# Optimization experiments

Measured on AMD Instinct MI355X. Metric: run time of the kernel, lower is better.

The kernel has to match this reference:

```python
import jax, jax.numpy as jnp
from jax import lax

D_MODEL = 1024
BATCH = 8
SEQ = 4096
DEPTH = 2
DEC_BATCH = 32
DEC_SEQ = 16
PAST_LEN = 4096

CHUNK = 64
N_MIXERS = 2
N_ATT_LAYERS = (DEPTH + 1) // 2
N_MLP_LAYERS = DEPTH // 2
N_HEADS = 8
QK_NOPE_DIM = 128
QK_ROPE_DIM = 64
V_HEAD_DIM = 128
Q_LORA_RANK = 384
KV_LORA_RANK = 256
ROPE_THETA = 10000.0
Q_BLOCK = 128
SGU_CHUNK = 128
SGU_WIDTH = D_MODEL
SGU_GROUPS = 8
SGU_GROUP_DIM = SGU_WIDTH // SGU_GROUPS
D_FF = 4 * D_MODEL
EPS = 1e-6


def rmsnorm(x, g):
    xf = x.astype(jnp.float32)
    y = xf * lax.rsqrt(jnp.mean(xf * xf, axis=-1, keepdims=True) + EPS)
    return (y * g.astype(jnp.float32)).astype(x.dtype)


def rope(x, pos):
    half = QK_ROPE_DIM // 2
    inv = 1.0 / (ROPE_THETA ** (jnp.arange(half, dtype=jnp.float32) / half))
    ang = pos.astype(jnp.float32)[:, None] * inv[None, :]
    shape = (1, pos.shape[0]) + (1,) * (x.ndim - 3) + (half,)
    cos = jnp.cos(ang).reshape(shape)
    sin = jnp.sin(ang).reshape(shape)
    xf = x.astype(jnp.float32)
    x1, x2 = xf[..., :half], xf[..., half:]
    return jnp.concatenate([x1 * cos - x2 * sin, x2 * cos + x1 * sin], axis=-1).astype(x.dtype)


def ada_modulation(c, w, b):
    m = jax.nn.silu(c) @ w + b
    return jnp.split(m, 6, axis=-1)


def modulated_norm(x, g, shift, scale):
    return rmsnorm(x, g) * (1 + scale[:, None, :]) + shift[:, None, :]


def mla_project(h, pos, p):
    w_in, g_qa, g_kva, w_q_up, g_qn, g_qr, g_kr = p['w_in'], p['g_qa'], p['g_kva'], p['w_q_up'], p['g_qn'], p['g_qr'], p['g_kr']
    B, T, _ = h.shape
    a = h @ w_in
    cq, ckv, kr = jnp.split(a, [Q_LORA_RANK, Q_LORA_RANK + KV_LORA_RANK], axis=-1)
    cq = rmsnorm(cq, g_qa)
    ckv = rmsnorm(ckv, g_kva)
    q = (cq @ w_q_up).reshape(B, T, N_HEADS, QK_NOPE_DIM + QK_ROPE_DIM)
    qn = rmsnorm(q[..., :QK_NOPE_DIM], g_qn)
    qr = rope(rmsnorm(q[..., QK_NOPE_DIM:], g_qr), pos)
    kr = rope(rmsnorm(kr, g_kr), pos)
    return qn, qr, ckv, kr


def mla_keys(ckv, w_uk, g_kn):
    return rmsnorm(jnp.einsum('bkl,lhd->bkhd', ckv, w_uk), g_kn)


def mla_attend(qn, qr, kn, kr, ckv, q_pos, k_pos):
    scale = (QK_NOPE_DIM + QK_ROPE_DIM) ** -0.5
    s = jnp.einsum('bqhd,bkhd->bhqk', qn, kn) + jnp.einsum('bqhr,bkr->bhqk', qr, kr)
    s = s.astype(jnp.float32) * scale
    visible = (k_pos[None, :] // CHUNK) <= (q_pos[:, None] // CHUNK)
    s = jnp.where(visible[None, None], s, jnp.finfo(jnp.float32).min)
    pr = jax.nn.softmax(s, axis=-1).astype(ckv.dtype)
    return jnp.einsum('bhqk,bkl->bqhl', pr, ckv)


def mla_out(o_lat, w_uv, w_o):
    B, T = o_lat.shape[:2]
    o = jnp.einsum('bqhl,lhd->bqhd', o_lat, w_uv).reshape(B, T, N_HEADS * V_HEAD_DIM)
    return o @ w_o


def mla_prompt_mixer(h, pos, p):
    qn, qr, ckv, kr = mla_project(h, pos, p)
    kn = mla_keys(ckv, p['w_uk'], p['g_kn'])
    B, T = h.shape[:2]
    nb = T // Q_BLOCK
    qn_b = qn.reshape(B, nb, Q_BLOCK, N_HEADS, QK_NOPE_DIM).swapaxes(0, 1)
    qr_b = qr.reshape(B, nb, Q_BLOCK, N_HEADS, QK_ROPE_DIM).swapaxes(0, 1)
    pos_b = pos.reshape(nb, Q_BLOCK)
    o = lax.map(lambda a: mla_attend(a[0], a[1], kn, kr, ckv, a[2], pos), (qn_b, qr_b, pos_b))
    o = o.swapaxes(0, 1).reshape(B, T, N_HEADS, KV_LORA_RANK)
    return mla_out(o, p['w_uv'], p['w_o']), ckv, kr


def mla_sample_mixer(h, pos, past_ckv, past_kpe, p):
    qn, qr, ckv_new, kr_new = mla_project(h, pos, p)
    ckv_all = jnp.concatenate([past_ckv, ckv_new], axis=1)
    kr_all = jnp.concatenate([past_kpe, kr_new], axis=1)
    kn = mla_keys(ckv_all, p['w_uk'], p['g_kn'])
    k_pos = jnp.arange(ckv_all.shape[1])
    o = mla_attend(qn, qr, kn, kr_all, ckv_all, pos, k_pos)
    return mla_out(o, p['w_uv'], p['w_o']), ckv_new, kr_new


def sgu_mix(u, v, w_s, b_s, idx):
    ii = jnp.arange(SGU_CHUNK)
    mask = (ii[None, :] // CHUNK) <= (ii[:, None] // CHUNK)
    w = jnp.where(mask[None], w_s, 0)
    w = w[:, idx[:, None], idx[None, :]]
    bias = b_s[:, idx].T[None, None, :, :, None]
    mixed = jnp.einsum('gij,bnjgc->bnigc', w, v) + bias
    return u * mixed


def chunk_mlp_mixer(h, idx, p):
    B, T, _ = h.shape
    Tc = idx.shape[0]
    n = T // Tc
    z = jax.nn.gelu(h @ p['w_in'])
    u, v = jnp.split(z, 2, axis=-1)
    v = rmsnorm(v, p['g_v'])
    shp = (B, n, Tc, SGU_GROUPS, SGU_GROUP_DIM)
    g = sgu_mix(u.reshape(shp), v.reshape(shp), p['w_s'], p['b_s'], idx).reshape(B, T, SGU_WIDTH)
    return g @ p['w_o'], v


def sq_relu_ffn(h, w1, w2):
    return jnp.square(jax.nn.relu(h @ w1)) @ w2


def setup_inputs(seed: int = 0) -> dict:
    key = jax.random.key(seed)
    ks = iter(jax.random.split(key, 48))

    def nrm(shape, scale):
        return jax.random.normal(next(ks), shape, jnp.float32) * scale

    def gain(shape):
        return 1.0 + nrm(shape, 0.05)

    NA, NB = N_ATT_LAYERS, N_MLP_LAYERS
    return {
        'x_prompt': nrm((BATCH, SEQ, D_MODEL), 1.0),
        'x_sample': nrm((DEC_BATCH, DEC_SEQ, D_MODEL), 1.0),
        'cache_ckv': nrm((NA, DEC_BATCH, PAST_LEN, KV_LORA_RANK), 1.0),
        'cache_kpe': nrm((NA, DEC_BATCH, PAST_LEN, QK_ROPE_DIM), 1.0),
        'c_prompt': nrm((BATCH, D_MODEL), 1.0),
        'c_sample': nrm((DEC_BATCH, D_MODEL), 1.0),
        'ada_w': nrm((DEPTH, D_MODEL, 6 * D_MODEL), 0.5 * D_MODEL ** -0.5),
        'ada_b': nrm((DEPTH, 6 * D_MODEL), 0.02),
        'norm1_g': gain((DEPTH, D_MODEL)),
        'norm2_g': gain((DEPTH, D_MODEL)),
        'ffn_w1': nrm((DEPTH, D_MODEL, D_FF), D_MODEL ** -0.5),
        'ffn_w2': nrm((DEPTH, D_FF, D_MODEL), D_FF ** -0.5),
        'mla_w_in': nrm((NA, D_MODEL, Q_LORA_RANK + KV_LORA_RANK + QK_ROPE_DIM), D_MODEL ** -0.5),
        'mla_g_qa': gain((NA, Q_LORA_RANK)),
        'mla_g_kva': gain((NA, KV_LORA_RANK)),
        'mla_w_q_up': nrm((NA, Q_LORA_RANK, N_HEADS * (QK_NOPE_DIM + QK_ROPE_DIM)), Q_LORA_RANK ** -0.5),
        'mla_w_uk': nrm((NA, KV_LORA_RANK, N_HEADS, QK_NOPE_DIM), KV_LORA_RANK ** -0.5),
        'mla_w_uv': nrm((NA, KV_LORA_RANK, N_HEADS, V_HEAD_DIM), KV_LORA_RANK ** -0.5),
        'mla_g_qn': gain((NA, QK_NOPE_DIM)),
        'mla_g_qr': gain((NA, QK_ROPE_DIM)),
        'mla_g_kn': gain((NA, QK_NOPE_DIM)),
        'mla_g_kr': gain((NA, QK_ROPE_DIM)),
        'mla_w_o': nrm((NA, N_HEADS * V_HEAD_DIM, D_MODEL), (N_HEADS * V_HEAD_DIM) ** -0.5),
        'cm_w_in': nrm((NB, D_MODEL, 2 * SGU_WIDTH), D_MODEL ** -0.5),
        'cm_g_v': gain((NB, SGU_WIDTH)),
        'cm_w_s': nrm((NB, SGU_GROUPS, SGU_CHUNK, SGU_CHUNK), SGU_CHUNK ** -0.5),
        'cm_b_s': gain((NB, SGU_GROUPS, SGU_CHUNK)),
        'cm_w_o': nrm((NB, SGU_WIDTH, D_MODEL), SGU_WIDTH ** -0.5),
    }


def reference(x_prompt, x_sample, cache_ckv, cache_kpe, c_prompt, c_sample,
              ada_w, ada_b, norm1_g, norm2_g, ffn_w1, ffn_w2,
              mla_w_in, mla_g_qa, mla_g_kva, mla_w_q_up, mla_w_uk, mla_w_uv,
              mla_g_qn, mla_g_qr, mla_g_kn, mla_g_kr, mla_w_o,
              cm_w_in, cm_g_v, cm_w_s, cm_b_s, cm_w_o):
    seq_p = x_prompt.shape[1]
    seq_s = x_sample.shape[1]
    past = cache_ckv.shape[2]
    pos_p = jnp.arange(seq_p)
    pos_s = past + jnp.arange(seq_s)
    idx_p = jnp.arange(SGU_CHUNK)
    idx_s = (past + jnp.arange(seq_s)) % SGU_CHUNK

    x_p, x_s = x_prompt, x_sample
    ckv_p_l, kpe_p_l, ckv_s_l, kpe_s_l, v_s_l = [], [], [], [], []
    for i in range(DEPTH):
        sh1_p, sc1_p, gt1_p, sh2_p, sc2_p, gt2_p = ada_modulation(c_prompt, ada_w[i], ada_b[i])
        sh1_s, sc1_s, gt1_s, sh2_s, sc2_s, gt2_s = ada_modulation(c_sample, ada_w[i], ada_b[i])
        h_p = modulated_norm(x_p, norm1_g[i], sh1_p, sc1_p)
        h_s = modulated_norm(x_s, norm1_g[i], sh1_s, sc1_s)
        if i % N_MIXERS == 0:
            a = i // N_MIXERS
            p = {'w_in': mla_w_in[a], 'g_qa': mla_g_qa[a], 'g_kva': mla_g_kva[a], 'w_q_up': mla_w_q_up[a],
                 'w_uk': mla_w_uk[a], 'w_uv': mla_w_uv[a], 'g_qn': mla_g_qn[a], 'g_qr': mla_g_qr[a],
                 'g_kn': mla_g_kn[a], 'g_kr': mla_g_kr[a], 'w_o': mla_w_o[a]}
            m_p, ckv_p, kpe_p = mla_prompt_mixer(h_p, pos_p, p)
            m_s, ckv_s, kpe_s = mla_sample_mixer(h_s, pos_s, cache_ckv[a], cache_kpe[a], p)
            ckv_p_l.append(ckv_p)
            kpe_p_l.append(kpe_p)
            ckv_s_l.append(ckv_s)
            kpe_s_l.append(kpe_s)
        else:
            b = i // N_MIXERS
            p = {'w_in': cm_w_in[b], 'g_v': cm_g_v[b], 'w_s': cm_w_s[b], 'b_s': cm_b_s[b], 'w_o': cm_w_o[b]}
            m_p, _ = chunk_mlp_mixer(h_p, idx_p, p)
            m_s, v_s = chunk_mlp_mixer(h_s, idx_s, p)
            v_s_l.append(v_s)
        x_p = x_p + gt1_p[:, None, :] * m_p
        x_s = x_s + gt1_s[:, None, :] * m_s
        f_p = sq_relu_ffn(modulated_norm(x_p, norm2_g[i], sh2_p, sc2_p), ffn_w1[i], ffn_w2[i])
        f_s = sq_relu_ffn(modulated_norm(x_s, norm2_g[i], sh2_s, sc2_s), ffn_w1[i], ffn_w2[i])
        x_p = x_p + gt2_p[:, None, :] * f_p
        x_s = x_s + gt2_s[:, None, :] * f_s

    return (x_p, x_s, jnp.stack(ckv_p_l), jnp.stack(kpe_p_l), jnp.stack(ckv_s_l), jnp.stack(kpe_s_l), jnp.stack(v_s_l))
```

## Files before the change

kernel.hip:

```cpp
#include <hip/hip_runtime.h>
#include <hip/hip_cooperative_groups.h>
#include <cstdio>
#include <cstdint>
namespace cg = cooperative_groups;

#define LAS __attribute__((address_space(3)))
typedef unsigned short bf16_t;
typedef short bf16x8 __attribute__((ext_vector_type(8)));
typedef short s16x4 __attribute__((ext_vector_type(4)));
typedef float f32x4 __attribute__((ext_vector_type(4)));
typedef float f32x2 __attribute__((ext_vector_type(2)));
typedef float f32x16 __attribute__((ext_vector_type(16)));
typedef unsigned u32x4 __attribute__((ext_vector_type(4)));
typedef unsigned u32x2 __attribute__((ext_vector_type(2)));

constexpr int DM = 1024, NB_P = 8, SEQ = 4096, NB_S = 32, DSEQ = 16, PAST = 4096;
constexpr int MP = NB_P * SEQ;
constexpr int MS = NB_S * DSEQ;
constexpr int MT = MP + MS;
constexpr int NSEQ = NB_P + NB_S;
constexpr int NH = 8, DNOPE = 128, DROPE = 64, DV = 128, QLORA = 384, KVLORA = 256, DFF = 4096;
constexpr int NCACHE = NB_S * PAST;
constexpr int MKN = MT + NCACHE;
constexpr int VTP = 33536;
// ... 229 lines not shown
#pragma unroll
                for (int bj = 0; bj < 2; ++bj)
#pragma unroll
                    for (int n = 0; n < 2; ++n) *(f32x4*)(rowp + bj * 128 + n * 16) = acc[ai][bj][m][n]; }
    }
};
struct EpiPart {
    static constexpr bool PERM = false, AFTER_DRAIN = false;
    float* P;
    __device__ __forceinline__ void operator()(const AccT& acc, const pg8::Unit& u, int wr, int wc, int fr, int fq) const {
        asm volatile("" : "+v"(fr), "+v"(fq));
        const int row0 = u.pm * 256 + wr * 64 + fr, col0 = u.pn * 256 + wc * 32 + 4 * fq;
        float* O = P + (size_t)u.pk * MS * DM;
#pragma unroll
        for (int ai = 0; ai < 2; ++ai)
#pragma unroll
            for (int m = 0; m < 4; ++m) { float* rowp = O + (size_t)(row0 + ai * 128 + m * 16) * DM + col0;
#pragma unroll
                for (int bj = 0; bj < 2; ++bj)
#pragma unroll
                    for (int n = 0; n < 2; ++n) *(f32x4*)(rowp + bj * 128 + n * 16) = acc[ai][bj][m][n]; }
    }
};
struct EpiResid {
    static constexpr bool PERM = false, AFTER_DRAIN = false;
    const float* xp; float* out; const float* gate;
    __device__ __forceinline__ void operator()(const AccT& acc, const pg8::Unit& u, int wr, int wc, int fr, int fq) const {
        asm volatile("" : "+v"(fr), "+v"(fq));
        const int row0 = u.pm * 256 + wr * 64 + fr, col0 = u.pn * 256 + wc * 32 + 4 * fq;
        const float* gp = gate + (size_t)(u.pm >> 4) * 6144 + col0;
        f32x4 gv[2][2];
#pragma unroll
        for (int bj = 0; bj < 2; ++bj)
#pragma unroll
            for (int n = 0; n < 2; ++n) gv[bj][n] = *(const f32x4*)(gp + bj * 128 + n * 16);
#pragma unroll
        for (int ai = 0; ai < 2; ++ai) {
            f32x4 xv[4][2][2];
#pragma unroll
            for (int m = 0; m < 4; ++m) { const float* xr = xp + (size_t)(row0 + ai * 128 + m * 16) * DM + col0;
#pragma unroll
                for (int bj = 0; bj < 2; ++bj)
#pragma unroll
                    for (int n = 0; n < 2; ++n) xv[m][bj][n] = *(const f32x4*)(xr + bj * 128 + n * 16); }
#pragma unroll
            for (int m = 0; m < 4; ++m) { float* op = out + (size_t)(row0 + ai * 128 + m * 16) * DM + col0;
#pragma unroll
                for (int bj = 0; bj < 2; ++bj)
#pragma unroll
                    for (int n = 0; n < 2; ++n) *(f32x4*)(op + bj * 128 + n * 16) = xv[m][bj][n] + gv[bj][n] * acc[ai][bj][m][n]; }
        }
    }
};
template <int ACT> struct EpiBf16 {
    static constexpr bool PERM = true, AFTER_DRAIN = false;
    bf16_t* O; int ldc;
    __device__ __forceinline__ void operator()(const AccT& acc, const pg8::Unit& u, int wr, int wc, int fr, int fq) const {
        asm volatile("" : "+v"(fr), "+v"(fq));
        const int row0 = u.pm * 256 + wr * 64 + fr, col0 = u.pn * 256 + wc * 32 + 8 * fq;
#pragma unroll
        for (int ai = 0; ai < 2; ++ai)
#pragma unroll
            for (int m = 0; m < 4; ++m) { bf16_t* rowp = O + (size_t)(row0 + ai * 128 + m * 16) * ldc + col0;
#pragma unroll
                for (int bj = 0; bj < 2; ++bj) { f32x4 v0 = acc[ai][bj][m][0], v1 = acc[ai][bj][m][1];
                    if (ACT == 1) {
#pragma unroll
                        for (int j = 0; j < 4; ++j) { const float a = fmaxf(v0[j], 0.f), b = fmaxf(v1[j], 0.f); v0[j] = a * a; v1[j] = b * b; } }
                    if (ACT == 2) {
#pragma unroll
                        for (int j = 0; j < 4; ++j) { v0[j] = gelu_tanh(v0[j]); v1[j] = gelu_tanh(v1[j]); } }
                    u32x4 w; w.x = cvt_pk_bf16(v0[0], v0[1]); w.y = cvt_pk_bf16(v0[2], v0[3]); w.z = cvt_pk_bf16(v1[0], v1[1]); w.w = cvt_pk_bf16(v1[2], v1[3]);
                    *(u32x4*)(rowp + bj * 128) = w; } }
    }
};
struct EpiVT {
    static constexpr bool PERM = true, AFTER_DRAIN = false;
    bf16_t* VT; float* SSV;
    __device__ __forceinline__ void operator()(const AccT& acc, const pg8::Unit& u, int wr, int wc, int fr, int fq) const {
        asm volatile("" : "+v"(fr), "+v"(fq));
        const int row0 = u.pm * 256 + wr * 64 + fr, col0 = u.pn * 256 + wc * 32 + 8 * fq;
        float s[2][2][4];
#pragma unroll
        for (int bj = 0; bj < 2; ++bj)
#pragma unroll
            for (int n = 0; n < 2; ++n)
#pragma unroll
                for (int j = 0; j < 4; ++j) s[bj][n][j] = 0.f;
#pragma unroll
        for (int ai = 0; ai < 2; ++ai)
#pragma unroll
            for (int m = 0; m < 4; ++m) { bf16_t* rowp = VT + (size_t)(row0 + ai * 128 + m * 16) * VTP + col0;
#pragma unroll
                for (int bj = 0; bj < 2; ++bj) { f32x4 v0 = acc[ai][bj][m][0], v1 = acc[ai][bj][m][1];
#pragma unroll
                    for (int j = 0; j < 4; ++j) { v0[j] = gelu_tanh(v0[j]); v1[j] = gelu_tanh(v1[j]); s[bj][0][j] += v0[j] * v0[j]; s[bj][1][j] += v1[j] * v1[j]; }
                    u32x4 w; w.x = cvt_pk_bf16(v0[0], v0[1]); w.y = cvt_pk_bf16(v0[2], v0[3]); w.z = cvt_pk_bf16(v1[0], v1[1]); w.w = cvt_pk_bf16(v1[2], v1[3]);
                    *(u32x4*)(rowp + bj * 128) = w; } }
        float* sp = SSV + (size_t)(u.pm * 2 + wr) * VTP + col0;
#pragma unroll
        for (int bj = 0; bj < 2; ++bj)
#pragma unroll
            for (int n = 0; n < 2; ++n) { f32x4 t;
#pragma unroll
                for (int j = 0; j < 4; ++j) { float x = s[bj][n][j]; x += swz_xor<1>(x); x += swz_xor<2>(x); x += swz_xor<4>(x); x += swz_xor<8>(x); t[j] = x; }
                if (fr == 0) *(f32x4*)(sp + bj * 128 + n * 4) = t; }
// ... 109 lines not shown
        *(u32x4*)(WT + (size_t)(drow + n) * K + k0 + 8 * c) = o; }
    LDS_WAIT(); asm volatile("" ::: "memory");
}
__device__ __forceinline__ void transpose_item(const float* W, int K, int N, bf16_t* WT, int item, bool qperm, LAS float* scr, int lane) {
    const int nblk = N / 32, kb = item / nblk, nb = item % nblk, n0 = 32 * nb;
    int drow = n0;
    if (qperm) { const int h = n0 / 192, e = n0 % 192; drow = (e < 128) ? h * 128 + e : 1024 + (h >> 2) * 256 + 128 * ((e - 128) >> 5) + 32 * (h & 3); }
    transpose_block(W, K, N, WT, 64 * kb, n0, drow, scr, lane);
}
__device__ __forceinline__ void ada_item(Frame& F, int item) {
    LOCAL_IDS();
    const int layer = item / 96, col0 = (item % 96) * 64, w = wave;
    LAS float* slab = (LAS float*)F.lds + w * 2560;
    const float* W = F.in[6] + (size_t)layer * 1024 * 6144;
    float acc[40];
#pragma unroll
    for (int b = 0; b < 40; ++b) acc[b] = 0.f;
    for (int hh = 0; hh < 2; ++hh) {
        const int kbase = 128 * w + 64 * hh;
#pragma unroll 8
        for (int b = 0; b < 40; ++b) { const float c = (b < NB_P ? F.in[4] + b * DM : F.in[5] + (b - NB_P) * DM)[kbase + lane];
            slab[lane * 40 + b] = c * __builtin_amdgcn_rcpf(1.f + __expf(-c)); }
        LDS_WAIT(); asm volatile("" ::: "memory");
        for (int kk = 0; kk < 64; ++kk) { const float wv = W[(size_t)(kbase + kk) * 6144 + col0 + lane];
#pragma unroll
            for (int b4 = 0; b4 < 10; ++b4) { const f32x4 s = *(const LAS f32x4*)(slab + kk * 40 + 4 * b4);
                acc[4 * b4 + 0] += s[0] * wv; acc[4 * b4 + 1] += s[1] * wv; acc[4 * b4 + 2] += s[2] * wv; acc[4 * b4 + 3] += s[3] * wv; } }
        LDS_WAIT(); asm volatile("" ::: "memory");
    }
    __syncthreads();
    LAS float* red = (LAS float*)F.lds;
#pragma unroll
    for (int b = 0; b < 40; ++b) red[(w * 40 + b) * 64 + lane] = acc[b];
    __syncthreads();
    float* MODF = (float*)(F.ws + WS_MODF) + (size_t)layer * 40 * 6144;
    const float* bias = F.in[7] + (size_t)layer * 6144;
    for (int o = tid; o < 2560; o += 512) { const int b = o >> 6, l = o & 63; float s = bias[col0 + l];
#pragma unroll
        for (int ww = 0; ww < 8; ++ww) s += red[(ww * 40 + b) * 64 + l];
        MODF[(size_t)b * 6144 + col0 + l] = s; }
    __syncthreads();
}
__device__ __forceinline__ void cvt8(const float* src, bf16_t* dst) {
    const f32x4 a = *(const f32x4*)src, b = *(const f32x4*)(src + 4);
    u32x4 w; w.x = cvt_pk_bf16(a[0], a[1]); w.y = cvt_pk_bf16(a[2], a[3]); w.z = cvt_pk_bf16(b[0], b[1]); w.w = cvt_pk_bf16(b[2], b[3]);
    *(u32x4*)dst = w;
}
__device__ __forceinline__ void p0_phase(Frame& F) {
    LOCAL_IDS();
    for (int it = blockIdx.x; it < 192; it += F.G) ada_item(F, it);
    LAS float* scr = (LAS float*)(F.lds + wave * 8704);
    const int gw = blockIdx.x * 8 + wave, NGW = F.G * 8;
    unsigned char* ws = F.ws;
    constexpr int I_WIN = 16 * 22, I_WQ = 6 * 48, I_WUK = 4 * 32, I_WO = 16 * 32, I_W1 = 16 * 128, I_W2 = 64 * 32;
    constexpr int NITEMS = I_WIN + I_WQ + 2 * I_WUK + I_WO + I_W1 + I_W2;
    for (int it = gw; it < NITEMS; it += NGW) {
        int r = it;
        if (r < I_WIN) { transpose_item(F.in[12], 1024, 704, (bf16_t*)(ws + WS_WIN), r, false, scr, lane); continue; } r -= I_WIN;
        if (r < I_WQ) { transpose_item(F.in[15], 384, 1536, (bf16_t*)(ws + WS_WQ), r, true, scr, lane); continue; } r -= I_WQ;
        if (r < I_WUK) { transpose_item(F.in[16], 256, 1024, (bf16_t*)(ws + WS_WUK), r, false, scr, lane); continue; } r -= I_WUK;
        if (r < I_WUK) { transpose_item(F.in[17], 256, 1024, (bf16_t*)(ws + WS_WUV), r, false, scr, lane); continue; } r -= I_WUK;
        if (r < I_WO) { transpose_item(F.in[22], 1024, 1024, (bf16_t*)(ws + WS_WO), r, false, scr, lane); continue; } r -= I_WO;
        if (r < I_W1) { transpose_item(F.in[10], 1024, 4096, (bf16_t*)(ws + WS_W1), r, false, scr, lane); continue; } r -= I_W1;
        transpose_item(F.in[11], 4096, 1024, (bf16_t*)(ws + WS_W2), r, false, scr, lane);
    }
    const long gt = (long)blockIdx.x * 512 + tid, NT = (long)F.G * 512;
    { const float* src = F.in[2]; bf16_t* dst = (bf16_t*)(ws + WS_CKV) + (size_t)MT * 256;
      for (long i = gt; i < (long)NCACHE * 256 / 8; i += NT) cvt8(src + i * 8, dst + i * 8); }
    { const float* src = F.in[3]; bf16_t* dst = (bf16_t*)(ws + WS_KPE);
      for (long i = gt; i < (long)NCACHE * 64 / 8; i += NT) cvt8(src + i * 8, dst + i * 8); }
    { const float* src = F.in[16]; const float* gk = F.in[20]; bf16_t* dst = (bf16_t*)(ws + WS_WUKN);
      for (long i = gt; i < 256 * 1024 / 8; i += NT) { const int d = (int)(i * 8) & 127;
          const f32x4 a = *(const f32x4*)(src + i * 8) * *(const f32x4*)(gk + d), b = *(const f32x4*)(src + i * 8 + 4) * *(const f32x4*)(gk + d + 4);
          u32x4 w; w.x = cvt_pk_bf16(a[0], a[1]); w.y = cvt_pk_bf16(a[2], a[3]); w.z = cvt_pk_bf16(b[0], b[1]); w.w = cvt_pk_bf16(b[2], b[3]);
          *(u32x4*)(dst + i * 8) = w; } }
}

__device__ __forceinline__ void deferred_transposes(Frame& F, int set, int widx, int nw) {
    LOCAL_IDS();
    LAS float* scr = (LAS float*)(F.lds + wave * 8704);
    unsigned char* ws = F.ws;
    constexpr int I_CWIN = 16 * 64, I_CWO = 16 * 32, I_W1 = 16 * 128, I_W2 = 64 * 32;
    if (set == 0) {
        for (int it = widx; it < I_CWIN + I_CWO + I_W1; it += nw) { int r = it;
            if (r < I_CWIN) { transpose_item(F.in[23], 1024, 2048, (bf16_t*)(ws + WS_CWIN), r, false, scr, lane); continue; } r -= I_CWIN;
            if (r < I_CWO) { transpose_item(F.in[27], 1024, 1024, (bf16_t*)(ws + WS_CWO), r, false, scr, lane); continue; } r -= I_CWO;
            transpose_item(F.in[10] + (size_t)1024 * 4096, 1024, 4096, (bf16_t*)(ws + WS_W1) + (size_t)4096 * 1024, r, false, scr, lane); }
    } else {
        for (int it = widx; it < I_W2; it += nw) transpose_item(F.in[11] + (size_t)1024 * 4096, 4096, 1024, (bf16_t*)(ws + WS_W2) + (size_t)4096 * 1024, it, false, scr, lane);
    }
}
__device__ __forceinline__ void tail_row(Frame& F, int row, int lane, const float* tgate, const float* tbase, f32x4 (&v)[4]) {
    const float* P = (const float*)(F.ws + WS_PBUF) + (size_t)(row - MP) * DM;
    const float* base = tbase ? tbase + (size_t)(row - MP) * DM : F.out + (size_t)row * DM;
    const float* gp = tgate + (size_t)row_seq(row) * 6144;
#pragma unroll
    for (int j = 0; j < 4; ++j) { const int c = 4 * lane + 256 * j; f32x4 s = *(const f32x4*)(P + c);
#pragma unroll
        for (int k = 1; k < KSPL; ++k) s += *(const f32x4*)(P + (size_t)k * MS * DM + c);
        v[j] = *(const f32x4*)(base + c) + *(const f32x4*)(gp + c) * s;
        *(f32x4*)(F.out + (size_t)row * DM + c) = v[j]; }
}
template <int SRC> __device__ __forceinline__ void modnorm_phase(Frame& F, int layer, int which, const float* tgate, const float* tbase) {
    LOCAL_IDS();
    const int gw = blockIdx.x * 8 + wave, NGW = F.G * 8;
    const float* g = (which ? F.in[9] : F.in[8]) + layer * DM;
    const float* MODF = (const float*)(F.ws + WS_MODF) + (size_t)layer * 40 * 6144;
    bf16_t* H = (bf16_t*)(F.ws + WS_H);
    for (int row = gw; row < MT; row += NGW) {
        const float* xr = SRC == 0 ? (row < MP ? F.in[0] + (size_t)row * DM : F.in[1] + (size_t)(row - MP) * DM) : F.out + (size_t)row * DM;
        const float* md = MODF + (size_t)row_seq(row) * 6144 + which * 3072;
        f32x4 v[4]; float ss = 0.f;
        if (tgate != nullptr && row >= MP) tail_row(F, row, lane, tgate, tbase, v);
        else {
#pragma unroll
            for (int j = 0; j < 4; ++j) v[j] = *(const f32x4*)(xr + 4 * lane + 256 * j); }
#pragma unroll
        for (int j = 0; j < 4; ++j) ss += (v[j][0] * v[j][0] + v[j][1] * v[j][1]) + (v[j][2] * v[j][2] + v[j][3] * v[j][3]);
        const float rs = __builtin_amdgcn_rsqf(wave_sum(ss) * (1.f / DM) + EPS);
#pragma unroll
        for (int j = 0; j < 4; ++j) { const int c = 4 * lane + 256 * j;
            const f32x4 gg = *(const f32x4*)(g + c), sh = *(const f32x4*)(md + c), sc = *(const f32x4*)(md + 1024 + c);
            const f32x4 o = v[j] * rs * gg * (sc + 1.f) + sh;
            u32x2 w; w.x = cvt_pk_bf16(o[0], o[1]); w.y = cvt_pk_bf16(o[2], o[3]);
            *(u32x2*)(H + (size_t)row * DM + c) = w; }
    }
}
__device__ __forceinline__ void final_tail_phase(Frame& F, const float* tgate) {
    LOCAL_IDS();
    const int gw = blockIdx.x * 8 + wave, NGW = F.G * 8;
    for (int row = MP + gw; row < MT; row += NGW) { f32x4 v[4]; tail_row(F, row, lane, tgate, nullptr, v); }
}

__device__ __forceinline__ void latent_phase(Frame& F) {
    LOCAL_IDS();
    const int gw = blockIdx.x * 8 + wave, NGW = F.G * 8;
    const float* A0 = (const float*)(F.ws + WS_A0);
    bf16_t* CQ = (bf16_t*)(F.ws + WS_CQ); bf16_t* CKV = (bf16_t*)(F.ws + WS_CKV); bf16_t* KR = (bf16_t*)(F.ws + WS_KR);
    const float* gqa = F.in[13]; const float* gkva = F.in[14]; const float* gkr = F.in[21];
    const float inv = rope_inv(lane & 31);
    for (int row = gw; row < MT; row += NGW) {
        const float* a = A0 + (size_t)row * 768;
        f32x2 q[3]; float s1 = 0.f;
#pragma unroll
        for (int j = 0; j < 3; ++j) { q[j] = *(const f32x2*)(a + 2 * lane + 128 * j); s1 += q[j][0] * q[j][0] + q[j][1] * q[j][1]; }
        const f32x4 kv = *(const f32x4*)(a + 384 + 4 * lane);
        float s2 = (kv[0] * kv[0] + kv[1] * kv[1]) + (kv[2] * kv[2] + kv[3] * kv[3]);
        const float kr = a[640 + lane]; float s3 = kr * kr;
        s1 = wave_sum(s1); s2 = wave_sum(s2); s3 = wave_sum(s3);
        const float r1 = __builtin_amdgcn_rsqf(s1 * (1.f / 384.f) + EPS), r2 = __builtin_amdgcn_rsqf(s2 * (1.f / 256.f) + EPS), r3 = __builtin_amdgcn_rsqf(s3 * (1.f / 64.f) + EPS);
#pragma unroll
        for (int j = 0; j < 3; ++j) { const int c = 2 * lane + 128 * j; const f32x2 gg = *(const f32x2*)(gqa + c);
            *(unsigned*)(CQ + (size_t)row * 384 + c) = cvt_pk_bf16(q[j][0] * r1 * gg[0], q[j][1] * r1 * gg[1]); }
        { const f32x4 gg = *(const f32x4*)(gkva + 4 * lane); const f32x4 o = kv * r2 * gg;
          float* op = row < MP ? F.out + OUT_CKVP + (size_t)row * 256 : F.out + OUT_CKVS + (size_t)(row - MP) * 256;
          *(f32x4*)(op + 4 * lane) = o;
          u32x2 w; w.x = cvt_pk_bf16(o[0], o[1]); w.y = cvt_pk_bf16(o[2], o[3]);
          *(u32x2*)(CKV + (size_t)row * 256 + 4 * lane) = w; }
        { const float y = kr * r3 * gkr[lane]; const auto yy = __builtin_amdgcn_permlane32_swap(__float_as_uint(y), __float_as_uint(y), false, false); const float yo = __uint_as_float(lane < 32 ? yy[1] : yy[0]);
          float sn, cs; sincos_rev((float)row_pos(row) * inv, sn, cs);
          const float o = lane < 32 ? y * cs - yo * sn : y * cs + yo * sn;
          float* op = row < MP ? F.out + OUT_KPEP + (size_t)row * 64 : F.out + OUT_KPES + (size_t)(row - MP) * 64;
          op[lane] = o; KR[(size_t)row * 64 + lane] = f2bf(o); }
    }
}

namespace att {
#define SBAR() __builtin_amdgcn_sched_barrier(0)
constexpr float THR = 8.f;
__device__ __forceinline__ int crow(int r, int hi) { return (r & 3) + 8 * (r >> 2) + 4 * hi; }
__device__ __forceinline__ void partialSM(f32x16& p0, f32x16& p1, float& m_reg, float& mn, float& alpha) {
    constexpr float C = SM_SCALE * 1.4426950408889634f;
    float pmax = p0[0];
#pragma unroll
    for (int r = 1; r < 16; ++r) pmax = fmaxf(pmax, p0[r]);
#pragma unroll
    for (int r = 0; r < 16; ++r) pmax = fmaxf(pmax, p1[r]);
    { auto rr = __builtin_amdgcn_permlane32_swap(__float_as_uint(pmax), __float_as_uint(pmax), false, false);
      pmax = fmaxf(__uint_as_float(rr[0]), __uint_as_float(rr[1])); }
    if (__builtin_expect(__all(pmax - m_reg <= THR / SM_SCALE), 1)) { mn = m_reg; alpha = 1.f; }
    else { mn = fmaxf(m_reg, pmax); alpha = __builtin_amdgcn_exp2f((m_reg - mn) * C); m_reg = mn; }
    const float mnC = -mn * C;
#pragma unroll
    for (int r = 0; r < 16; ++r) p0[r] = fmaf(p0[r], C, mnC);
// ... 392 lines not shown
struct XcdBarrier {
    unsigned* bar; unsigned x;
    volatile LAS unsigned* st;
};

__device__ __forceinline__ XcdBarrier xcd_barrier_post(unsigned* bar, volatile LAS unsigned* st) {
    XcdBarrier b; b.bar = bar; b.x = xb_xcc_id(); b.st = st;
    if (threadIdx.x == 0) (void)xb_add(&bar[XB_XCNT(b.x)], 1u);
    return b;
}
__device__ __forceinline__ void xcd_barrier_complete(unsigned* bar, unsigned x, unsigned& nloc, unsigned& nx) {
    const unsigned G = gridDim.x * gridDim.y * gridDim.z;
    unsigned sum, cnt, mine, sp = 0u;
    for (;;) {
        sum = 0u; cnt = 0u; mine = 0u;
#pragma unroll
        for (unsigned j = 0; j < 16; ++j) { const unsigned c = xb_ld(&bar[XB_XCNT(j)]); sum += c; cnt += (c > 0u) ? 1u : 0u; mine = (j == x) ? c : mine; }
        if (sum == G) break;
        __builtin_amdgcn_s_sleep(1);
        if ((++sp & 255u) == 0u) { if (xb_ld(&bar[XB_TMO])) break; if (sp > XB_SPIN_CAP) { atomicAdd(&bar[XB_TMO], 1u); break; } }
    }
    nloc = mine > 0u ? mine : 1u; nx = cnt > 0u ? cnt : 1u;
}

__device__ __forceinline__ void xcd_barrier(const XcdBarrier& b) {
    asm volatile("s_waitcnt vmcnt(0)" ::: "memory");
    __syncthreads();
    if (threadIdx.x == 0) {
        unsigned* bar = b.bar;
        __builtin_amdgcn_s_waitcnt(0);
        unsigned nloc = b.st[0], nx = b.st[1];
        if (nloc == 0u) { xcd_barrier_complete(bar, b.x, nloc, nx); b.st[0] = nloc; b.st[1] = nx; }
        const unsigned old = xb_add(&bar[XB_XSUB(b.x)], 1u);
        const unsigned gen = old / nloc;
        if (old + 1u == (gen + 1u) * nloc) {
            __builtin_amdgcn_fence(__ATOMIC_RELEASE, "agent");
            asm volatile("s_waitcnt vmcnt(0)" ::: "memory");
            const unsigned og = xb_add(&bar[XB_TOP], 1u);
            const unsigned tg = og / nx;
            if (og + 1u == (tg + 1u) * nx) xb_add(&bar[XB_TOPGEN], 1u);
            else XB_SPIN(xb_ld(&bar[XB_TOPGEN]) == tg, bar);
            __builtin_amdgcn_fence(__ATOMIC_ACQUIRE, "agent");
            xb_add(&bar[XB_XGEN(b.x)], 1u);
            asm volatile("s_waitcnt vmcnt(0)" ::: "memory");
        } else {
            XB_SPIN(xb_ld(&bar[XB_XGEN(b.x)]) == gen, bar);
            __builtin_amdgcn_fence(__ATOMIC_ACQUIRE, "agent");
            asm volatile("s_waitcnt vmcnt(0)" ::: "memory");
        }
    }
    __syncthreads();
}

constexpr int N_PHASES = 19;
__global__ void __launch_bounds__(512, 2) fwd_megakernel(Args args) {
    extern __shared__ __attribute__((aligned(16))) unsigned char lds_raw[];
    cg::grid_group grid = cg::this_grid();
    Frame F;
    F.lds = (LAS unsigned char*)lds_raw;
    F.G = gridDim.x;
    F.in = args.in; F.out = args.out; F.ws = args.ws;
    unsigned char* ws = args.ws;
    const int lo = args.ph_lo, hi = args.ph_hi;
    { volatile LAS unsigned* st = (volatile LAS unsigned*)(F.lds + LDS_MISC + 16); if (threadIdx.x < 2) st[threadIdx.x] = 0u; __syncthreads(); }
    XcdBarrier xbar = xcd_barrier_post((unsigned*)(ws + WS_CTL + 4096), (volatile LAS unsigned*)(F.lds + LDS_MISC + 16));
    LAS float* red = (LAS float*)(F.lds + LDS_RED);
    const float* MODF = (const float*)(ws + WS_MODF);
#ifndef PHASE_MASK
#define PHASE_MASK 0xFFFFFFFFu
#endif
#define PH(k) ((((PHASE_MASK) >> (k)) & 1u) && lo <= (k) && (k) < hi)
#ifndef REPEAT_MASK
#define REPEAT_MASK 0u
#endif
#define REP(k) for (int rep_ = 0; rep_ < 1 + (int)(((REPEAT_MASK) >> (k)) & 1u); ++rep_)
#define SEAM(k) do { if (PH(k) && PH((k) + 1)) { if ((k) == 0) { \
        asm volatile("s_waitcnt vmcnt(0) lgkmcnt(0)" ::: "memory"); __syncthreads(); \
        if (threadIdx.x == 0) { __builtin_amdgcn_fence(__ATOMIC_RELEASE, "agent"); asm volatile("s_waitcnt vmcnt(0)" ::: "memory"); } \
        grid.sync(); \
        if (threadIdx.x == 0) { __builtin_amdgcn_fence(__ATOMIC_ACQUIRE, "agent"); asm volatile("s_waitcnt vmcnt(0)" ::: "memory"); } \
        __syncthreads(); } else xcd_barrier(xbar); } } while (0)
#define GEMM(EPI, A_, B_, M_, N_, K_, E_) do { int k_ = (K_); asm volatile("" : "+s"(k_)); pg8::Gemm g_{(const bf16_t*)(A_), (const bf16_t*)(B_), (M_), (N_), k_, k_}; pg8::StaticOrder S_; S_.init((M_), (N_), F.G, (int)((blockIdx.x + gemm_rot_) % F.G)); \
        pg8::gemm_phase<EPI, pg8::StaticOrder, true, true>(F.lds, g_, S_, (E_)); } while (0)

#define GEMM_TAIL(A_, B_, KFULL_) do { int k_ = (KFULL_) / KSPL; asm volatile("" : "+s"(k_)); pg8::Gemm g_{(const bf16_t*)(A_), (const bf16_t*)(B_), MS, 1024, k_, (KFULL_)}; pg8::TailOrder S_; S_.init(MS, 1024, KSPL, F.G, (int)blockIdx.x); \
        EpiPart E_{(float*)(ws + WS_PBUF)}; pg8::gemm_phase<EpiPart, pg8::TailOrder, true, true>(F.lds, g_, S_, E_); } while (0)
    int gemm_rot_ = 0;
    if (PH(0)) REP(0) p0_phase(F);
    SEAM(0);
    if (PH(1)) REP(1) modnorm_phase<0>(F, 0, 0, nullptr, nullptr);
    SEAM(1);
    if (PH(2)) REP(2) { EpiF32 E{(float*)(ws + WS_A0), 768}; GEMM(EpiF32, ws + WS_H, ws + WS_WIN, MT, 768, 1024, E);
        if (blockIdx.x >= 134) { EpiKN E2{(bf16_t*)(ws + WS_KN), (float*)(ws + WS_RS), F.in[20], red, MKN / 256 - 92}; int k_ = 256; asm volatile("" : "+s"(k_));
            pg8::Gemm g_{(const bf16_t*)(ws + WS_CKV) + (size_t)(MKN / 256 - 92) * 256 * 256, (const bf16_t*)(ws + WS_WUK), 92 * 256, 1024, k_, k_}; pg8::StaticOrder S_; S_.init(92 * 256, 1024, 122, (int)blockIdx.x - 134);
            pg8::gemm_phase<EpiKN, pg8::StaticOrder, true, true>(F.lds, g_, S_, E2); } }
    SEAM(2);
    if (PH(3)) REP(3) latent_phase(F);
    SEAM(3);
    if (PH(4)) REP(4) {
#if !defined(P4_ONLY) || P4_ONLY == 1
        { EpiKN E{(bf16_t*)(ws + WS_KN), (float*)(ws + WS_RS), F.in[20], red, 0}; GEMM(EpiKN, ws + WS_CKV, ws + WS_WUK, MKN - 92 * 256, 1024, 256, E); }
#endif
#if !defined(P4_ONLY) || P4_ONLY == 2
        gemm_rot_ = 96;
        { EpiQ E{(bf16_t*)(ws + WS_A0), F.in[18], F.in[19], red}; GEMM(EpiQ, ws + WS_CQ, ws + WS_WQ, MT, 1536, 384, E); }
#endif
#if !defined(P4_ONLY) || P4_ONLY == 3
        gemm_rot_ = 56;
        { EpiBf16<0> E{(bf16_t*)(ws + WS_V), 1024}; GEMM(EpiBf16<0>, ws + WS_CKV, ws + WS_WUV, MT, 1024, 256, E); }
        gemm_rot_ = 0;
#endif
    }
    SEAM(4);
    if (PH(5)) REP(5) attention_phase(F, (unsigned*)(ws + WS_CTL) + rep_, rep_ != 0);
    SEAM(5);
    if (PH(6)) REP(6) combine_phase(F);
    SEAM(6);
    if (PH(7)) REP(7) { EpiResid E{F.in[0], F.out, MODF + 2048}; GEMM(EpiResid, ws + WS_H, ws + WS_WO, MP, 1024, 1024, E); GEMM_TAIL(ws + WS_H + (size_t)MP * 1024 * 2, ws + WS_WO, 1024); }
    SEAM(7);
    if (PH(8)) REP(8) modnorm_phase<1>(F, 0, 1, MODF + 2048, F.in[1]);
    SEAM(8);
    if (PH(9)) REP(9) { EpiBf16<1> E{(bf16_t*)(ws + WS_HF), 4096}; GEMM(EpiBf16<1>, ws + WS_H, ws + WS_W1, MT, 4096, 1024, E);
        if (blockIdx.x >= 32 && rep_ == 0) deferred_transposes(F, 0, ((int)blockIdx.x - 32) * 8 + __builtin_amdgcn_readfirstlane((int)threadIdx.x >> 6), (F.G - 32) * 8); }
    SEAM(9);
    if (PH(10)) REP(10) { EpiResid E{F.out, F.out, MODF + 5120}; GEMM(EpiResid, ws + WS_HF, ws + WS_W2, MP, 1024, 4096, E); GEMM_TAIL(ws + WS_HF + (size_t)MP * 4096 * 2, ws + WS_W2, 4096); }
#ifdef DUP_W2
    if (PH(10)) { EpiBf16<0> E{(bf16_t*)(ws + WS_H), 1024}; GEMM(EpiBf16<0>, ws + WS_HF, ws + WS_W2, MP, 1024, 4096, E); }
#endif
#ifdef EXTRA_SYNCS
    for (int es_ = 0; es_ < EXTRA_SYNCS; ++es_) SEAM(10);
#endif
    SEAM(10);
    if (PH(11)) REP(11) modnorm_phase<1>(F, 1, 0, MODF + 5120, nullptr);
    SEAM(11);
    if (PH(12)) REP(12) {
        { EpiBf16<2> E{(bf16_t*)(ws + WS_U), 1024}; GEMM(EpiBf16<2>, ws + WS_H, ws + WS_CWIN, MT, 1024, 1024, E); }
        gemm_rot_ = 128;
        { EpiVT E{(bf16_t*)(ws + WS_VT), (float*)(ws + WS_SSV)}; GEMM(EpiVT, ws + WS_CWIN + (size_t)1024 * 1024 * 2, ws + WS_H, 1024, MT, 1024, E); }
        gemm_rot_ = 0;
        { const int bx = (int)blockIdx.x; const bool busy = bx < 8 || (bx >= 128 && bx < 136);
          if (!busy && rep_ == 0) { const int hidx = bx < 128 ? bx - 8 : bx - 16; deferred_transposes(F, 1, hidx * 8 + __builtin_amdgcn_readfirstlane((int)threadIdx.x >> 6), (F.G - 16) * 8); } }
    }
    SEAM(12);
    if (PH(13)) REP(13) sgu_phase(F);
    SEAM(13);
    if (PH(14)) REP(14) { EpiResid E{F.out, F.out, MODF + 40 * 6144 + 2048}; GEMM(EpiResid, ws + WS_G, ws + WS_CWO, MP, 1024, 1024, E); GEMM_TAIL(ws + WS_G + (size_t)MP * 1024 * 2, ws + WS_CWO, 1024); }
    SEAM(14);
    if (PH(15)) REP(15) modnorm_phase<1>(F, 1, 1, MODF + 40 * 6144 + 2048, nullptr);
    SEAM(15);
    if (PH(16)) REP(16) { EpiBf16<1> E{(bf16_t*)(ws + WS_HF), 4096}; GEMM(EpiBf16<1>, ws + WS_H, ws + WS_W1 + (size_t)4096 * 1024 * 2, MT, 4096, 1024, E); }
    SEAM(16);
    if (PH(17)) REP(17) { EpiResid E{F.out, F.out, MODF + 40 * 6144 + 5120}; GEMM(EpiResid, ws + WS_HF, ws + WS_W2 + (size_t)4096 * 1024 * 2, MP, 1024, 4096, E); GEMM_TAIL(ws + WS_HF + (size_t)MP * 4096 * 2, ws + WS_W2 + (size_t)4096 * 1024 * 2, 4096); }
    SEAM(17);
    if (PH(18)) REP(18) final_tail_phase(F, MODF + 40 * 6144 + 5120);
#undef PH
#undef SEAM
#undef GEMM
#undef GEMM_TAIL
}

#ifndef MK_N_LAUNCHES
#define MK_N_LAUNCHES 1
#endif
extern "C" void kernel_launch(void* const* d_in, const int* in_sizes, int n_in, void* d_out, int out_size, void* d_ws, size_t ws_size, hipStream_t stream) {
    static int grid = 0;
    if (grid == 0) {
        if (n_in != 28 || (size_t)out_size != OUT_END || ws_size < WS_END) { fprintf(stderr, "kernel_launch: unexpected shapes: n_in %d out %d ws %zu\n", n_in, out_size, ws_size); grid = -1; return; }
        int dev = 0, cus = 0, per_cu = 0;
        hipGetDevice(&dev); hipDeviceGetAttribute(&cus, hipDeviceAttributeMultiprocessorCount, dev);
        if (hipFuncSetAttribute((const void*)fwd_megakernel, hipFuncAttributeMaxDynamicSharedMemorySize, LDS_BYTES) != hipSuccess) { fprintf(stderr, "kernel_launch: hipFuncSetAttribute failed\n"); grid = -1; return; }
        if (hipOccupancyMaxActiveBlocksPerMultiprocessor(&per_cu, (const void*)fwd_megakernel, 512, LDS_BYTES) != hipSuccess || per_cu < 1) { fprintf(stderr, "kernel_launch: occupancy query says %d\n", per_cu); per_cu = 1; }
        (void)hipGetLastError();
        grid = cus;
        fprintf(stderr, "kernel_launch: grid %d (per_cu %d)\n", grid, per_cu);
    }
    if (grid < 0) return;
    (void)hipMemsetAsync((char*)d_ws + WS_CTL, 0, CTL_BYTES, stream);
    Args a{};
    for (int i = 0; i < 28; ++i) a.in[i] = (const float*)d_in[i];
    a.out = (float*)d_out; a.ws = (unsigned char*)d_ws;
#if MK_N_LAUNCHES == 1
#ifndef PH_HI_TEST
#define PH_HI_TEST N_PHASES
#endif
    a.ph_lo = 0; a.ph_hi = PH_HI_TEST;
    void* params[] = {&a};
    hipError_t e = hipLaunchCooperativeKernel((const void*)fwd_megakernel, dim3(grid), dim3(512), params, LDS_BYTES, stream);
    if (e != hipSuccess) fprintf(stderr, "kernel_launch: cooperative launch failed: %s (grid %d)\n", hipGetErrorString(e), grid);
#else
    for (int p = 0; p < N_PHASES; ++p) { a.ph_lo = p; a.ph_hi = p + 1; hipLaunchKernelGGL(fwd_megakernel, dim3(grid), dim3(512), LDS_BYTES, stream, a); }
#endif
}
```

Before: 2.703 ms.

## Keep intermediate residual stream in bf16 workspace and move deferred transposes to prologue

The residual stream between sub-layers is now stored as bf16 in a workspace buffer instead of fp32 in the output, read and written by new templated residual epilogues and by the modnorm/tail paths. Only the last FFN residual writes fp32 to the output. This halves residual read/write traffic across several GEMM epilogues and norm phases, at the cost of bf16 rounding of the residual stream between layers. Separately, the weight transposes that were deferred and overlapped with later GEMM phases now all run in the initial prologue phase, which lengthens that phase but removes work from the GEMM phases.

```diff
diff --git a/kernel.hip b/kernel.hip
--- a/kernel.hip
+++ b/kernel.hip
@@ -305,6 +305,36 @@
         }
     }
 };
+template <bool IN32, bool OUT32> struct EpiResidB {
+    static constexpr bool PERM = true, AFTER_DRAIN = false;
+    const void* xin; void* xout; const float* gate;
+    __device__ __forceinline__ void operator()(const AccT& acc, const pg8::Unit& u, int wr, int wc, int fr, int fq) const {
+        asm volatile("" : "+v"(fr), "+v"(fq));
+        const int row0 = u.pm * 256 + wr * 64 + fr, col0 = u.pn * 256 + wc * 32 + 8 * fq;
+        const float* gp = gate + (size_t)(u.pm >> 4) * 6144 + col0;
+        f32x4 gv[2][2];
+#pragma unroll
+        for (int bj = 0; bj < 2; ++bj) { gv[bj][0] = *(const f32x4*)(gp + bj * 128); gv[bj][1] = *(const f32x4*)(gp + bj * 128 + 4); }
+#pragma unroll
+        for (int ai = 0; ai < 2; ++ai) {
+            f32x4 xa[4][2][2];
+#pragma unroll
+            for (int m = 0; m < 4; ++m) { const size_t ro = (size_t)(row0 + ai * 128 + m * 16) * DM + col0;
+#pragma unroll
+                for (int bj = 0; bj < 2; ++bj) {
+                    if (IN32) { const float* xr = (const float*)xin + ro + bj * 128; xa[m][bj][0] = *(const f32x4*)xr; xa[m][bj][1] = *(const f32x4*)(xr + 4); }
+                    else { const u32x4 w = *(const u32x4*)((const bf16_t*)xin + ro + bj * 128);
+                        xa[m][bj][0] = (f32x4){bflo(w.x), bfhi(w.x), bflo(w.y), bfhi(w.y)}; xa[m][bj][1] = (f32x4){bflo(w.z), bfhi(w.z), bflo(w.w), bfhi(w.w)}; } } }
+#pragma unroll
+            for (int m = 0; m < 4; ++m) { const size_t ro = (size_t)(row0 + ai * 128 + m * 16) * DM + col0;
+#pragma unroll
+                for (int bj = 0; bj < 2; ++bj) { const f32x4 x0 = xa[m][bj][0] + gv[bj][0] * acc[ai][bj][m][0], x1 = xa[m][bj][1] + gv[bj][1] * acc[ai][bj][m][1];
+                    if (OUT32) { float* op = (float*)xout + ro + bj * 128; *(f32x4*)op = x0; *(f32x4*)(op + 4) = x1; }
+                    else { u32x4 w; w.x = cvt_pk_bf16(x0[0], x0[1]); w.y = cvt_pk_bf16(x0[2], x0[3]); w.z = cvt_pk_bf16(x1[0], x1[1]); w.w = cvt_pk_bf16(x1[2], x1[3]);
+                        *(u32x4*)((bf16_t*)xout + ro + bj * 128) = w; } } }
+        }
+    }
+};
 template <int ACT> struct EpiBf16 {
     static constexpr bool PERM = true, AFTER_DRAIN = false;
     bf16_t* O; int ldc;
@@ -520,8 +550,8 @@
     LAS float* scr = (LAS float*)(F.lds + wave * 8704);
     const int gw = blockIdx.x * 8 + wave, NGW = F.G * 8;
     unsigned char* ws = F.ws;
-    constexpr int I_WIN = 16 * 22, I_WQ = 6 * 48, I_WUK = 4 * 32, I_WO = 16 * 32, I_W1 = 16 * 128, I_W2 = 64 * 32;
-    constexpr int NITEMS = I_WIN + I_WQ + 2 * I_WUK + I_WO + I_W1 + I_W2;
+    constexpr int I_WIN = 16 * 22, I_WQ = 6 * 48, I_WUK = 4 * 32, I_WO = 16 * 32, I_W1 = 16 * 128, I_W2 = 64 * 32, I_CWIN = 16 * 64;
+    constexpr int NITEMS = I_WIN + I_WQ + 2 * I_WUK + I_WO + 2 * I_W1 + 2 * I_W2 + I_CWIN + I_WO;
     for (int it = gw; it < NITEMS; it += NGW) {
         int r = it;
         if (r < I_WIN) { transpose_item(F.in[12], 1024, 704, (bf16_t*)(ws + WS_WIN), r, false, scr, lane); continue; } r -= I_WIN;
@@ -529,8 +559,10 @@
         if (r < I_WUK) { transpose_item(F.in[16], 256, 1024, (bf16_t*)(ws + WS_WUK), r, false, scr, lane); continue; } r -= I_WUK;
         if (r < I_WUK) { transpose_item(F.in[17], 256, 1024, (bf16_t*)(ws + WS_WUV), r, false, scr, lane); continue; } r -= I_WUK;
         if (r < I_WO) { transpose_item(F.in[22], 1024, 1024, (bf16_t*)(ws + WS_WO), r, false, scr, lane); continue; } r -= I_WO;
-        if (r < I_W1) { transpose_item(F.in[10], 1024, 4096, (bf16_t*)(ws + WS_W1), r, false, scr, lane); continue; } r -= I_W1;
-        transpose_item(F.in[11], 4096, 1024, (bf16_t*)(ws + WS_W2), r, false, scr, lane);
+        if (r < 2 * I_W1) { const int l = r / I_W1; transpose_item(F.in[10] + (size_t)l * 1024 * 4096, 1024, 4096, (bf16_t*)(ws + WS_W1) + (size_t)l * 4096 * 1024, r % I_W1, false, scr, lane); continue; } r -= 2 * I_W1;
+        if (r < 2 * I_W2) { const int l = r / I_W2; transpose_item(F.in[11] + (size_t)l * 1024 * 4096, 4096, 1024, (bf16_t*)(ws + WS_W2) + (size_t)l * 4096 * 1024, r % I_W2, false, scr, lane); continue; } r -= 2 * I_W2;
+        if (r < I_CWIN) { transpose_item(F.in[23], 1024, 2048, (bf16_t*)(ws + WS_CWIN), r, false, scr, lane); continue; } r -= I_CWIN;
+        transpose_item(F.in[27], 1024, 1024, (bf16_t*)(ws + WS_CWO), r, false, scr, lane);
     }
     const long gt = (long)blockIdx.x * 512 + tid, NT = (long)F.G * 512;
     { const float* src = F.in[2]; bf16_t* dst = (bf16_t*)(ws + WS_CKV) + (size_t)MT * 256;
@@ -544,30 +576,19 @@
           *(u32x4*)(dst + i * 8) = w; } }
 }
 
-__device__ __forceinline__ void deferred_transposes(Frame& F, int set, int widx, int nw) {
-    LOCAL_IDS();
-    LAS float* scr = (LAS float*)(F.lds + wave * 8704);
-    unsigned char* ws = F.ws;
-    constexpr int I_CWIN = 16 * 64, I_CWO = 16 * 32, I_W1 = 16 * 128, I_W2 = 64 * 32;
-    if (set == 0) {
-        for (int it = widx; it < I_CWIN + I_CWO + I_W1; it += nw) { int r = it;
-            if (r < I_CWIN) { transpose_item(F.in[23], 1024, 2048, (bf16_t*)(ws + WS_CWIN), r, false, scr, lane); continue; } r -= I_CWIN;
-            if (r < I_CWO) { transpose_item(F.in[27], 1024, 1024, (bf16_t*)(ws + WS_CWO), r, false, scr, lane); continue; } r -= I_CWO;
-            transpose_item(F.in[10] + (size_t)1024 * 4096, 1024, 4096, (bf16_t*)(ws + WS_W1) + (size_t)4096 * 1024, r, false, scr, lane); }
-    } else {
-        for (int it = widx; it < I_W2; it += nw) transpose_item(F.in[11] + (size_t)1024 * 4096, 4096, 1024, (bf16_t*)(ws + WS_W2) + (size_t)4096 * 1024, it, false, scr, lane);
-    }
-}
-__device__ __forceinline__ void tail_row(Frame& F, int row, int lane, const float* tgate, const float* tbase, f32x4 (&v)[4]) {
+__device__ __forceinline__ void xb_load(const bf16_t* p, f32x4& v) { const u32x2 w = *(const u32x2*)p; v = (f32x4){bflo(w.x), bfhi(w.x), bflo(w.y), bfhi(w.y)}; }
+__device__ __forceinline__ void tail_row(Frame& F, int row, int lane, const float* tgate, const float* tbase, f32x4 (&v)[4], bool to_out) {
     const float* P = (const float*)(F.ws + WS_PBUF) + (size_t)(row - MP) * DM;
-    const float* base = tbase ? tbase + (size_t)(row - MP) * DM : F.out + (size_t)row * DM;
+    bf16_t* XB = (bf16_t*)(F.ws + WS_V);
     const float* gp = tgate + (size_t)row_seq(row) * 6144;
 #pragma unroll
     for (int j = 0; j < 4; ++j) { const int c = 4 * lane + 256 * j; f32x4 s = *(const f32x4*)(P + c);
 #pragma unroll
         for (int k = 1; k < KSPL; ++k) s += *(const f32x4*)(P + (size_t)k * MS * DM + c);
-        v[j] = *(const f32x4*)(base + c) + *(const f32x4*)(gp + c) * s;
-        *(f32x4*)(F.out + (size_t)row * DM + c) = v[j]; }
+        f32x4 base; if (tbase) base = *(const f32x4*)(tbase + (size_t)(row - MP) * DM + c); else xb_load(XB + (size_t)row * DM + c, base);
+        v[j] = base + *(const f32x4*)(gp + c) * s;
+        if (to_out) *(f32x4*)(F.out + (size_t)row * DM + c) = v[j];
+        else { u32x2 w; w.x = cvt_pk_bf16(v[j][0], v[j][1]); w.y = cvt_pk_bf16(v[j][2], v[j][3]); *(u32x2*)(XB + (size_t)row * DM + c) = w; } }
 }
 template <int SRC> __device__ __forceinline__ void modnorm_phase(Frame& F, int layer, int which, const float* tgate, const float* tbase) {
     LOCAL_IDS();
@@ -579,10 +600,10 @@
         const float* xr = SRC == 0 ? (row < MP ? F.in[0] + (size_t)row * DM : F.in[1] + (size_t)(row - MP) * DM) : F.out + (size_t)row * DM;
         const float* md = MODF + (size_t)row_seq(row) * 6144 + which * 3072;
         f32x4 v[4]; float ss = 0.f;
-        if (tgate != nullptr && row >= MP) tail_row(F, row, lane, tgate, tbase, v);
+        if (tgate != nullptr && row >= MP) tail_row(F, row, lane, tgate, tbase, v, false);
         else {
 #pragma unroll
-            for (int j = 0; j < 4; ++j) v[j] = *(const f32x4*)(xr + 4 * lane + 256 * j); }
+            for (int j = 0; j < 4; ++j) { if (SRC == 0) v[j] = *(const f32x4*)(xr + 4 * lane + 256 * j); else xb_load((const bf16_t*)(F.ws + WS_V) + (size_t)row * DM + 4 * lane + 256 * j, v[j]); } }
 #pragma unroll
         for (int j = 0; j < 4; ++j) ss += (v[j][0] * v[j][0] + v[j][1] * v[j][1]) + (v[j][2] * v[j][2] + v[j][3] * v[j][3]);
         const float rs = __builtin_amdgcn_rsqf(wave_sum(ss) * (1.f / DM) + EPS);
@@ -597,7 +618,7 @@
 __device__ __forceinline__ void final_tail_phase(Frame& F, const float* tgate) {
     LOCAL_IDS();
     const int gw = blockIdx.x * 8 + wave, NGW = F.G * 8;
-    for (int row = MP + gw; row < MT; row += NGW) { f32x4 v[4]; tail_row(F, row, lane, tgate, nullptr, v); }
+    for (int row = MP + gw; row < MT; row += NGW) { f32x4 v[4]; tail_row(F, row, lane, tgate, nullptr, v, true); }
 }
 
 __device__ __forceinline__ void latent_phase(Frame& F) {
@@ -1096,6 +1117,7 @@
     __syncthreads();
 }
 
+typedef EpiResidB<true, false> RB_TF; typedef EpiResidB<false, false> RB_FF; typedef EpiResidB<false, true> RB_FT;
 constexpr int N_PHASES = 19;
 __global__ void __launch_bounds__(512, 2) fwd_megakernel(Args args) {
     extern __shared__ __attribute__((aligned(16))) unsigned char lds_raw[];
@@ -1160,14 +1182,13 @@
     SEAM(5);
     if (PH(6)) REP(6) combine_phase(F);
     SEAM(6);
-    if (PH(7)) REP(7) { EpiResid E{F.in[0], F.out, MODF + 2048}; GEMM(EpiResid, ws + WS_H, ws + WS_WO, MP, 1024, 1024, E); GEMM_TAIL(ws + WS_H + (size_t)MP * 1024 * 2, ws + WS_WO, 1024); }
+    if (PH(7)) REP(7) { EpiResidB<true, false> E{F.in[0], ws + WS_V, MODF + 2048}; GEMM(RB_TF, ws + WS_H, ws + WS_WO, MP, 1024, 1024, E); GEMM_TAIL(ws + WS_H + (size_t)MP * 1024 * 2, ws + WS_WO, 1024); }
     SEAM(7);
     if (PH(8)) REP(8) modnorm_phase<1>(F, 0, 1, MODF + 2048, F.in[1]);
     SEAM(8);
-    if (PH(9)) REP(9) { EpiBf16<1> E{(bf16_t*)(ws + WS_HF), 4096}; GEMM(EpiBf16<1>, ws + WS_H, ws + WS_W1, MT, 4096, 1024, E);
-        if (blockIdx.x >= 32 && rep_ == 0) deferred_transposes(F, 0, ((int)blockIdx.x - 32) * 8 + __builtin_amdgcn_readfirstlane((int)threadIdx.x >> 6), (F.G - 32) * 8); }
+    if (PH(9)) REP(9) { EpiBf16<1> E{(bf16_t*)(ws + WS_HF), 4096}; GEMM(EpiBf16<1>, ws + WS_H, ws + WS_W1, MT, 4096, 1024, E); }
     SEAM(9);
-    if (PH(10)) REP(10) { EpiResid E{F.out, F.out, MODF + 5120}; GEMM(EpiResid, ws + WS_HF, ws + WS_W2, MP, 1024, 4096, E); GEMM_TAIL(ws + WS_HF + (size_t)MP * 4096 * 2, ws + WS_W2, 4096); }
+    if (PH(10)) REP(10) { EpiResidB<false, false> E{ws + WS_V, ws + WS_V, MODF + 5120}; GEMM(RB_FF, ws + WS_HF, ws + WS_W2, MP, 1024, 4096, E); GEMM_TAIL(ws + WS_HF + (size_t)MP * 4096 * 2, ws + WS_W2, 4096); }
 #ifdef DUP_W2
     if (PH(10)) { EpiBf16<0> E{(bf16_t*)(ws + WS_H), 1024}; GEMM(EpiBf16<0>, ws + WS_HF, ws + WS_W2, MP, 1024, 4096, E); }
 #endif
@@ -1182,19 +1203,17 @@
         gemm_rot_ = 128;
         { EpiVT E{(bf16_t*)(ws + WS_VT), (float*)(ws + WS_SSV)}; GEMM(EpiVT, ws + WS_CWIN + (size_t)1024 * 1024 * 2, ws + WS_H, 1024, MT, 1024, E); }
         gemm_rot_ = 0;
-        { const int bx = (int)blockIdx.x; const bool busy = bx < 8 || (bx >= 128 && bx < 136);
-          if (!busy && rep_ == 0) { const int hidx = bx < 128 ? bx - 8 : bx - 16; deferred_transposes(F, 1, hidx * 8 + __builtin_amdgcn_readfirstlane((int)threadIdx.x >> 6), (F.G - 16) * 8); } }
     }
     SEAM(12);
     if (PH(13)) REP(13) sgu_phase(F);
     SEAM(13);
-    if (PH(14)) REP(14) { EpiResid E{F.out, F.out, MODF + 40 * 6144 + 2048}; GEMM(EpiResid, ws + WS_G, ws + WS_CWO, MP, 1024, 1024, E); GEMM_TAIL(ws + WS_G + (size_t)MP * 1024 * 2, ws + WS_CWO, 1024); }
+    if (PH(14)) REP(14) { EpiResidB<false, false> E{ws + WS_V, ws + WS_V, MODF + 40 * 6144 + 2048}; GEMM(RB_FF, ws + WS_G, ws + WS_CWO, MP, 1024, 1024, E); GEMM_TAIL(ws + WS_G + (size_t)MP * 1024 * 2, ws + WS_CWO, 1024); }
     SEAM(14);
     if (PH(15)) REP(15) modnorm_phase<1>(F, 1, 1, MODF + 40 * 6144 + 2048, nullptr);
     SEAM(15);
     if (PH(16)) REP(16) { EpiBf16<1> E{(bf16_t*)(ws + WS_HF), 4096}; GEMM(EpiBf16<1>, ws + WS_H, ws + WS_W1 + (size_t)4096 * 1024 * 2, MT, 4096, 1024, E); }
     SEAM(16);
-    if (PH(17)) REP(17) { EpiResid E{F.out, F.out, MODF + 40 * 6144 + 5120}; GEMM(EpiResid, ws + WS_HF, ws + WS_W2 + (size_t)4096 * 1024 * 2, MP, 1024, 4096, E); GEMM_TAIL(ws + WS_HF + (size_t)MP * 4096 * 2, ws + WS_W2 + (size_t)4096 * 1024 * 2, 4096); }
+    if (PH(17)) REP(17) { EpiResidB<false, true> E{ws + WS_V, F.out, MODF + 40 * 6144 + 5120}; GEMM(RB_FT, ws + WS_HF, ws + WS_W2 + (size_t)4096 * 1024 * 2, MP, 1024, 4096, E); GEMM_TAIL(ws + WS_HF + (size_t)MP * 4096 * 2, ws + WS_W2 + (size_t)4096 * 1024 * 2, 4096); }
     SEAM(17);
     if (PH(18)) REP(18) final_tail_phase(F, MODF + 40 * 6144 + 5120);
 #undef PH
```

Result: faster. 2.624 ms (-2.9%).
